# Kernel optimization log

Measured on AMD Instinct MI355X. Metric: run time of the kernel, lower is better.

The kernel has to match this reference:

```python
"""One inference step (prompt group + sample group, shared weights) of a 2-layer hybrid
autoregressive decoder trunk.

Layer i uses token mixer (i mod 2): even layers = causal multi-scale pooling mixer
(PoolFormer style, 4 channel groups, trailing windows 2/4/8/16, cumulative-sum form,
mean minus self, per-group linear map, per-channel scale); odd layers = sliding-window
(128) grouped-query attention with learned per-head sinks (gpt-oss style) and rotary
positions, computed in banded 128-query blocks. Every layer is a macaron sandwich:
  x += 1/2 * SwiGLU(RMSNorm(x)); x += Mixer(RMSNorm(x)); x += 1/2 * SwiGLU(RMSNorm(x))
followed at the end of the trunk by one final RMSNorm.

Inputs
  x_prompt   (BATCH, SEQ, D_MODEL)             positions 0..SEQ-1
  x_sample   (DEC_BATCH, DEC_SEQ, D_MODEL)     positions PAST_LEN..PAST_LEN+DEC_SEQ-1
  state_pool (N_POOL_LAYERS, DEC_BATCH, 15, D_MODEL)   last 15 normalised mixer-input rows
  cache_k    (N_ATTN_LAYERS, DEC_BATCH, 128, 4, 64)    last 128 rotated keys (window buffer)
  cache_v    (N_ATTN_LAYERS, DEC_BATCH, 128, 4, 64)    last 128 values (window buffer)
  weights (see setup_inputs)
Output tuple
  y_prompt        (BATCH, SEQ, D_MODEL)
  y_sample        (DEC_BATCH, DEC_SEQ, D_MODEL)
  new_pool_prompt (N_POOL_LAYERS, BATCH, 15, D_MODEL)
  new_pool_sample (N_POOL_LAYERS, DEC_BATCH, 15, D_MODEL)
  new_k_prompt    (N_ATTN_LAYERS, BATCH, 128, 4, 64)
  new_v_prompt    (N_ATTN_LAYERS, BATCH, 128, 4, 64)
  new_k_sample    (N_ATTN_LAYERS, DEC_BATCH, 128, 4, 64)
  new_v_sample    (N_ATTN_LAYERS, DEC_BATCH, 128, 4, 64)
with N_POOL_LAYERS = ceil(DEPTH/2), N_ATTN_LAYERS = floor(DEPTH/2).
"""
import jax, jax.numpy as jnp
from jax import lax

D_MODEL = 1024
BATCH = 8
SEQ = 2048
DEPTH = 2
DEC_BATCH = 128
DEC_SEQ = 8
PAST_LEN = 8192

N_MIXERS = 2
POOL_WINDOWS = (2, 4, 8, 16)
N_POOL_GROUPS = 4
POOL_GROUP_DIM = D_MODEL // N_POOL_GROUPS
POOL_PREFIX = max(POOL_WINDOWS) - 1
N_HEADS = 16
N_KV_HEADS = 4
HEAD_DIM = 64
GROUP = N_HEADS // N_KV_HEADS
WINDOW = 128
ROPE_THETA = 10000.0
D_FF = 2816
Q_DIM = N_HEADS * HEAD_DIM
KV_DIM = N_KV_HEADS * HEAD_DIM
QKV_DIM = Q_DIM + 2 * KV_DIM
RMS_EPS = 1e-6
NEG_INF = -1e30


def rmsnorm(x, g):
    xf = x.astype(jnp.float32)
    y = xf * lax.rsqrt(jnp.mean(xf * xf, axis=-1, keepdims=True) + RMS_EPS)
    return (y * g.astype(jnp.float32)).astype(x.dtype)


def half_ffn(x, g, w_in, w_out):
    h = rmsnorm(x, g) @ w_in
    gate, up = h[..., :D_FF], h[..., D_FF:]
    return x + 0.5 * ((jax.nn.silu(gate) * up) @ w_out)


def pool_mix(u, prefix, start_pos, w, scale):
    """Causal multi-scale pooling: per group mean over trailing window minus self.
    u (B,T,D) normalised input, prefix (B,15,D) previous rows, start_pos = position of u[:,0]."""
    T = u.shape[1]
    P = POOL_PREFIX
    ext = jnp.concatenate([prefix.astype(u.dtype), u], axis=1)
    c = jnp.cumsum(ext.astype(jnp.float32), axis=1)
    c = jnp.pad(c, ((0, 0), (1, 0), (0, 0)))
    n_seen = start_pos + jnp.arange(T) + 1
    outs = []
    for gi, wg in enumerate(POOL_WINDOWS):
        sl = slice(gi * POOL_GROUP_DIM, (gi + 1) * POOL_GROUP_DIM)
        s = c[:, P + 1:P + T + 1, sl] - c[:, P + 1 - wg:P + T + 1 - wg, sl]
        cnt = jnp.minimum(n_seen, wg).astype(jnp.float32)[:, None]
        p = s / cnt - u[..., sl].astype(jnp.float32)
        outs.append(jnp.einsum("btc,cd->btd", p, w[gi].astype(jnp.float32)))
    y = jnp.concatenate(outs, axis=-1) * scale.astype(jnp.float32)
    return y.astype(u.dtype), ext[:, -P:]


def rope(x, pos):
    half = HEAD_DIM // 2
    inv = ROPE_THETA ** (-jnp.arange(half, dtype=jnp.float32) / half)
    ang = pos.astype(jnp.float32)[:, None] * inv[None, :]
    cos = jnp.cos(ang)[:, None, :]
    sin = jnp.sin(ang)[:, None, :]
    xf = x.astype(jnp.float32)
    x1, x2 = xf[..., :half], xf[..., half:]
    return jnp.concatenate([x1 * cos - x2 * sin, x2 * cos + x1 * sin], axis=-1).astype(x.dtype)


def project_qkv(u, pos, w_qkv, b_qkv):
    h = u @ w_qkv + b_qkv
    lead = u.shape[:-1]
    q = h[..., :Q_DIM].reshape(*lead, N_HEADS, HEAD_DIM)
    k = h[..., Q_DIM:Q_DIM + KV_DIM].reshape(*lead, N_KV_HEADS, HEAD_DIM)
    v = h[..., Q_DIM + KV_DIM:].reshape(*lead, N_KV_HEADS, HEAD_DIM)
    return rope(q, pos), rope(k, pos), v


def band_mask(qpos, kpos):
    d = qpos[..., :, None] - kpos[..., None, :]
    return (d >= 0) & (d < WINDOW) & (kpos[..., None, :] >= 0)


def attend_with_sinks(q, k, v, mask, sinks):
    s = jnp.einsum("...qhgd,...khd->...hgqk", q, k).astype(jnp.float32) * (HEAD_DIM ** -0.5)
    s = jnp.where(mask, s, NEG_INF)
    sink = sinks.astype(jnp.float32).reshape(N_KV_HEADS, GROUP, 1, 1)
    m = jnp.maximum(jnp.max(s, axis=-1, keepdims=True), sink)
    e = jnp.exp(s - m)
    p = e / (jnp.sum(e, axis=-1, keepdims=True) + jnp.exp(sink - m))
    return jnp.einsum("...hgqk,...khd->...qhgd", p.astype(v.dtype), v)


def swa_prompt(u, w_qkv, b_qkv, w_o, b_o, sinks):
    B, T, _ = u.shape
    nb = T // WINDOW
    pos = jnp.arange(T)
    q, k, v = project_qkv(u, pos, w_qkv, b_qkv)
    qb = q.reshape(B, nb, WINDOW, N_KV_HEADS, GROUP, HEAD_DIM)
    pad = jnp.zeros((B, WINDOW, N_KV_HEADS, HEAD_DIM), k.dtype)
    kb = jnp.concatenate([pad, k], axis=1).reshape(B, nb + 1, WINDOW, N_KV_HEADS, HEAD_DIM)
    vb = jnp.concatenate([pad, v], axis=1).reshape(B, nb + 1, WINDOW, N_KV_HEADS, HEAD_DIM)
    kband = jnp.concatenate([kb[:, :-1], kb[:, 1:]], axis=2)
    vband = jnp.concatenate([vb[:, :-1], vb[:, 1:]], axis=2)
    qpos = pos.reshape(nb, WINDOW)
    kpos = jnp.arange(nb)[:, None] * WINDOW - WINDOW + jnp.arange(2 * WINDOW)[None, :]
    mask = band_mask(qpos, kpos)[None, :, None, None]
    o = attend_with_sinks(qb, kband, vband, mask, sinks).reshape(B, T, Q_DIM)
    return o @ w_o + b_o, k[:, -WINDOW:], v[:, -WINDOW:]


def swa_sample(u, k_buf, v_buf, w_qkv, b_qkv, w_o, b_o, sinks):
    B, T, _ = u.shape
    pos = PAST_LEN + jnp.arange(T)
    q, k, v = project_qkv(u, pos, w_qkv, b_qkv)
    kk = jnp.concatenate([k_buf.astype(k.dtype), k], axis=1)
    vv = jnp.concatenate([v_buf.astype(v.dtype), v], axis=1)
    kpos = PAST_LEN - WINDOW + jnp.arange(WINDOW + T)
    mask = band_mask(pos, kpos)[None, None, None]
    qg = q.reshape(B, T, N_KV_HEADS, GROUP, HEAD_DIM)
    o = attend_with_sinks(qg, kk, vv, mask, sinks).reshape(B, T, Q_DIM)
    return o @ w_o + b_o, kk[:, -WINDOW:], vv[:, -WINDOW:]


def setup_inputs(seed: int = 0) -> dict:
    key = jax.random.key(seed)
    ks = jax.random.split(key, 24)
    f32 = jnp.float32
    n_pool = (DEPTH + 1) // 2
    n_attn = DEPTH // 2
    nrm = lambda k, s: jax.random.normal(k, s, f32)
    return {
        "x_prompt": nrm(ks[0], (BATCH, SEQ, D_MODEL)),
        "x_sample": nrm(ks[1], (DEC_BATCH, DEC_SEQ, D_MODEL)),
        "state_pool": nrm(ks[2], (n_pool, DEC_BATCH, POOL_PREFIX, D_MODEL)),
        "cache_k": nrm(ks[3], (n_attn, DEC_BATCH, WINDOW, N_KV_HEADS, HEAD_DIM)),
        "cache_v": nrm(ks[4], (n_attn, DEC_BATCH, WINDOW, N_KV_HEADS, HEAD_DIM)),
        "norm_ffn1": 1.0 + 0.05 * nrm(ks[5], (DEPTH, D_MODEL)),
        "ffn1_w_in": nrm(ks[6], (DEPTH, D_MODEL, 2 * D_FF)) * D_MODEL ** -0.5,
        "ffn1_w_out": nrm(ks[7], (DEPTH, D_FF, D_MODEL)) * D_FF ** -0.5,
        "norm_mix": 1.0 + 0.05 * nrm(ks[8], (DEPTH, D_MODEL)),
        "norm_ffn2": 1.0 + 0.05 * nrm(ks[9], (DEPTH, D_MODEL)),
        "ffn2_w_in": nrm(ks[10], (DEPTH, D_MODEL, 2 * D_FF)) * D_MODEL ** -0.5,
        "ffn2_w_out": nrm(ks[11], (DEPTH, D_FF, D_MODEL)) * D_FF ** -0.5,
        "pool_w": nrm(ks[12], (n_pool, N_POOL_GROUPS, POOL_GROUP_DIM, POOL_GROUP_DIM)) * POOL_GROUP_DIM ** -0.5,
        "pool_scale": 1.0 + 0.05 * nrm(ks[13], (n_pool, D_MODEL)),
        "attn_w_qkv": nrm(ks[14], (n_attn, D_MODEL, QKV_DIM)) * D_MODEL ** -0.5,
        "attn_b_qkv": 0.02 * nrm(ks[15], (n_attn, QKV_DIM)),
        "attn_w_o": nrm(ks[16], (n_attn, Q_DIM, D_MODEL)) * Q_DIM ** -0.5,
        "attn_b_o": 0.02 * nrm(ks[17], (n_attn, D_MODEL)),
        "attn_sinks": nrm(ks[18], (n_attn, N_HEADS)),
        "norm_final": 1.0 + 0.05 * nrm(ks[19], (D_MODEL,)),
    }


def reference(x_prompt, x_sample, state_pool, cache_k, cache_v,
              norm_ffn1, ffn1_w_in, ffn1_w_out, norm_mix, norm_ffn2, ffn2_w_in, ffn2_w_out,
              pool_w, pool_scale, attn_w_qkv, attn_b_qkv, attn_w_o, attn_b_o, attn_sinks,
              norm_final):
    xp, xs = x_prompt, x_sample
    pool_p, pool_s, kp_l, vp_l, ks_l, vs_l = [], [], [], [], [], []
    for i in range(DEPTH):
        xp = half_ffn(xp, norm_ffn1[i], ffn1_w_in[i], ffn1_w_out[i])
        xs = half_ffn(xs, norm_ffn1[i], ffn1_w_in[i], ffn1_w_out[i])
        up = rmsnorm(xp, norm_mix[i])
        us = rmsnorm(xs, norm_mix[i])
        j = i // N_MIXERS
        if i % N_MIXERS == 0:
            zeros = jnp.zeros((up.shape[0], POOL_PREFIX, D_MODEL), up.dtype)
            yp, sp = pool_mix(up, zeros, 0, pool_w[j], pool_scale[j])
            ys, ss = pool_mix(us, state_pool[j], PAST_LEN, pool_w[j], pool_scale[j])
            pool_p.append(sp)
            pool_s.append(ss)
        else:
            yp, kp, vp = swa_prompt(up, attn_w_qkv[j], attn_b_qkv[j], attn_w_o[j], attn_b_o[j], attn_sinks[j])
            ys, kn, vn = swa_sample(us, cache_k[j], cache_v[j], attn_w_qkv[j], attn_b_qkv[j],
                                    attn_w_o[j], attn_b_o[j], attn_sinks[j])
            kp_l.append(kp)
            vp_l.append(vp)
            ks_l.append(kn)
            vs_l.append(vn)
        xp = xp + yp
        xs = xs + ys
        xp = half_ffn(xp, norm_ffn2[i], ffn2_w_in[i], ffn2_w_out[i])
        xs = half_ffn(xs, norm_ffn2[i], ffn2_w_in[i], ffn2_w_out[i])
    y_prompt = rmsnorm(xp, norm_final)
    y_sample = rmsnorm(xs, norm_final)
    new_pool_prompt = jnp.stack(pool_p)
    new_pool_sample = jnp.stack(pool_s)
    new_k_prompt = jnp.stack(kp_l)
    new_v_prompt = jnp.stack(vp_l)
    new_k_sample = jnp.stack(ks_l)
    new_v_sample = jnp.stack(vs_l)
    return (y_prompt, y_sample, new_pool_prompt, new_pool_sample,
            new_k_prompt, new_v_prompt, new_k_sample, new_v_sample)
```

## Files before the change

kernel.hip:

```cpp
#include <hip/hip_runtime.h>
#include <cstdio>
#include <cstdint>

#ifndef PHMASK
#define PHMASK 255
#endif
#ifndef PROBE_NULL_EPI
#define PROBE_NULL_EPI 0
#endif
#ifndef DUP_MASK
#define DUP_MASK 0
#endif
#ifndef MK_ONE_LAUNCH
#define MK_ONE_LAUNCH 1
#endif

constexpr int DM = 1024, DFF = 2816, NPB = 8, TPS = 2048, MP = NPB * TPS, NSB = 128, TSS = 8, MS = NSB * TSS, MT = MP + MS;
constexpr int QKVN = 1536, NHEAD = 16, NKV = 4, HD = 64, KVD = 256;
constexpr int PAST = 8192;
constexpr float RMS_EPS = 1e-6f;
constexpr float LOG2E = 1.4426950408889634f;
constexpr float QSCALE = 0.125f * LOG2E;
constexpr size_t O_Y = 0;
constexpr size_t O_POOLP = (size_t)MT * DM;
// ... 58 lines not shown
#pragma unroll
        for (int ai = 0; ai < 2; ++ai)
#pragma unroll
            for (int m = 0; m < 4; ++m) sq[ai][m] = *(const f32x4*)(ssq + (size_t)(row0 + ai * HALF + m * 16) * 4);
#pragma unroll
        for (int ai = 0; ai < 2; ++ai)
#pragma unroll
            for (int m = 0; m < 4; ++m) {
                const int row = row0 + ai * HALF + m * 16;
                const float rs = rstd_of(sq[ai][m]);
                unsigned w[4];
#pragma unroll
                for (int n = 0; n < 2; ++n) {
                    float o[4];
#pragma unroll
                    for (int i = 0; i < 4; ++i) { const float g = acc[ai][0][m][n][i] * rs, up = acc[ai][1][m][n][i] * rs;
                        const float e = __builtin_amdgcn_exp2f(-g * LOG2E); o[i] = g * __builtin_amdgcn_rcpf(1.0f + e) * up; }
                    w[2 * n] = cvt_pk_bf16(o[0], o[1]); w[2 * n + 1] = cvt_pk_bf16(o[2], o[3]);
                }
                *(u32x4*)(H + (size_t)row * DFF + col0) = (u32x4){w[0], w[1], w[2], w[3]};
            }
    }
};
struct EpiRes {
    static constexpr bool PERM = false, AFTER_DRAIN = false;
    const float* xold_lo; const float* xold_hi; float* xnew; bf16_t* xb; float* ssq; const float* bias; float accs;
    __device__ __forceinline__ void operator()(const f32x4 (&acc)[2][2][4][2], const Unit& u, int wr, int wc, int fr, int fq, PG8_LAS unsigned char* xl, int tid) const {
        if (xnew == nullptr) return;
        const int row0 = u.pm * BM + wr * 64 + fr, col0 = u.pn * BM + wc * 32 + 4 * fq;
        PG8_LAS float* scr = (PG8_LAS float*)xl;
        f32x4 bv[2][2];
#pragma unroll
        for (int bj = 0; bj < 2; ++bj)
#pragma unroll
            for (int n = 0; n < 2; ++n) bv[bj][n] = bias ? *(const f32x4*)(bias + col0 + bj * HALF + n * 16) : (f32x4){0.f, 0.f, 0.f, 0.f};
#pragma unroll
        for (int ai = 0; ai < 2; ++ai) {
            f32x4 xo[4][2][2];
#pragma unroll
            for (int m = 0; m < 4; ++m) {
                const int row = row0 + ai * HALF + m * 16;
                const float* xp = (row < MP) ? xold_lo + (size_t)row * DM + col0 : xold_hi + (size_t)(row - MP) * DM + col0;
#pragma unroll
                for (int bj = 0; bj < 2; ++bj)
#pragma unroll
                    for (int n = 0; n < 2; ++n) xo[m][bj][n] = *(const f32x4*)(xp + bj * HALF + n * 16);
            }
#pragma unroll
            for (int m = 0; m < 4; ++m) {
                const int row = row0 + ai * HALF + m * 16;
                float* xn = xnew + (size_t)row * DM + col0; bf16_t* xbp = xb + (size_t)row * DM + col0;
                float sm = 0.f;
#pragma unroll
                for (int bj = 0; bj < 2; ++bj)
#pragma unroll
                    for (int n = 0; n < 2; ++n) {
                        const f32x4 v = xo[m][bj][n] + acc[ai][bj][m][n] * accs + bv[bj][n];
                        *(f32x4*)(xn + bj * HALF + n * 16) = v;
                        *(u32x2*)(xbp + bj * HALF + n * 16) = (u32x2){cvt_pk_bf16(v[0], v[1]), cvt_pk_bf16(v[2], v[3])};
                        sm += (v[0] * v[0] + v[1] * v[1]) + (v[2] * v[2] + v[3] * v[3]);
                    }
                { const int ln = fr + 16 * fq; sm += xor_shfl(sm, ln, 16); sm += xor_shfl(sm, ln, 32); }
                if (fq == 0) scr[(ai * HALF + wr * 64 + m * 16 + fr) * 4 + wc] = sm;
            }
            asm volatile("" ::: "memory");
        }
        asm volatile("s_waitcnt lgkmcnt(0)" ::: "memory"); __builtin_amdgcn_s_barrier(); asm volatile("" ::: "memory");
        if (tid < BM) { const f32x4 p = *(const PG8_LAS f32x4*)(scr + tid * 4); ssq[(size_t)(u.pm * BM + tid) * 4 + u.pn] = (p[0] + p[1]) + (p[2] + p[3]); }
    }
};
struct EpiSlab {
    static constexpr bool PERM = false, AFTER_DRAIN = false;
    float* slab;
    __device__ __forceinline__ void operator()(const f32x4 (&acc)[2][2][4][2], const Unit& u, int wr, int wc, int fr, int fq, PG8_LAS unsigned char* xl, int tid) const {
        const int unit = u.ks * 16 + (u.pm - 64) * 4 + u.pn;
        f32x4* dst = (f32x4*)slab + (size_t)unit * 32 * 512 + tid;
#pragma unroll
        for (int ai = 0; ai < 2; ++ai)
#pragma unroll
            for (int bj = 0; bj < 2; ++bj)
#pragma unroll
                for (int m = 0; m < 4; ++m)
#pragma unroll
                    for (int n = 0; n < 2; ++n) dst[(size_t)(ai * 16 + bj * 8 + m * 2 + n) * 512] = acc[ai][bj][m][n];
    }
};
struct EpiQKV {
    static constexpr bool PERM = true, AFTER_DRAIN = false;
    bf16_t* Q; bf16_t* K; bf16_t* V; const float* ssq; const float* bias; const float* rope; float* out;
// ... 285 lines not shown
            else XB_SPIN(xb_ld(&bar[XB_TOPGEN]) == tg, bar);
            __builtin_amdgcn_fence(__ATOMIC_ACQUIRE, "agent");
            xb_add(&bar[XB_XGEN(b.x)], 1u);
            asm volatile("s_waitcnt vmcnt(0)" ::: "memory");
        } else {
            XB_SPIN(xb_ld(&bar[XB_XGEN(b.x)]) == gen, bar);
            __builtin_amdgcn_fence(__ATOMIC_ACQUIRE, "agent");
            asm volatile("s_waitcnt vmcnt(0)" ::: "memory");
        }
    }
    __syncthreads();
}

struct Frame {
    LAS unsigned char* lds;
    int tid, lane, wave, vcu, G;
};
__device__ __forceinline__ float wave_sum(float v, int lane) {
#pragma unroll
    for (int o = 1; o < 64; o <<= 1) v += pg8::xor_shfl(v, lane, o);
    return v;
}

__device__ __forceinline__ void transpose_item(const float* W, int ldw, bf16* WT, int K, int drow0, int scol0, int k0, const float* kscale, const float* nscale, float cscale, LAS float* scr, int lane) {
    const float ns = nscale ? nscale[drow0 + (lane & 31)] * cscale : cscale;
#pragma unroll 8
    for (int i = 0; i < 32; ++i) { const int kk = 2 * i + (lane >> 5); float w = W[(size_t)(k0 + kk) * ldw + scol0 + (lane & 31)] * ns; if (kscale) w *= kscale[k0 + kk]; scr[kk * 33 + (lane & 31)] = w; }
    LDS_WAIT(); asm volatile("" ::: "memory");
    const int c = lane & 7;
#pragma unroll
    for (int j = 0; j < 4; ++j) { const int n = (lane >> 3) + 8 * j; const LAS float* s = scr + (8 * c) * 33 + n;
        v4u o; o.x = pk2(s[0 * 33], s[1 * 33]); o.y = pk2(s[2 * 33], s[3 * 33]); o.z = pk2(s[4 * 33], s[5 * 33]); o.w = pk2(s[6 * 33], s[7 * 33]);
        *(GAS v4u*)(WT + (size_t)(drow0 + n) * K + k0 + 8 * c) = o; }
    LDS_WAIT(); asm volatile("" ::: "memory");
}
struct Args { const float* in[20]; float* out; unsigned char* ws; int ph_lo, ph_hi; };
typedef const __attribute__((address_space(4))) Args* ArgsP;
struct Ptrs {
    ArgsP ap;
#define PTR_ACC(name, idx) __device__ __forceinline__ const float* name() const { return ap->in[idx]; }
    PTR_ACC(xp, 0) PTR_ACC(xs, 1) PTR_ACC(spool, 2) PTR_ACC(ck, 3) PTR_ACC(cv, 4) PTR_ACC(n1, 5) PTR_ACC(w1in, 6) PTR_ACC(w1out, 7) PTR_ACC(nmix, 8) PTR_ACC(n2, 9)
    PTR_ACC(w2in, 10) PTR_ACC(w2out, 11) PTR_ACC(poolw, 12) PTR_ACC(pscale, 13) PTR_ACC(wqkv, 14) PTR_ACC(bqkv, 15) PTR_ACC(wo, 16) PTR_ACC(bo, 17) PTR_ACC(sinks, 18) PTR_ACC(nfin, 19)
#undef PTR_ACC
    __device__ __forceinline__ float* out() const { return ap->out; }
    __device__ __forceinline__ unsigned char* ws() const { return ap->ws; }
};
__device__ __forceinline__ void p0_prologue(const Frame& F, const Ptrs& P) {
    LAS float* scr = (LAS float*)(F.lds + RING_OFF + F.wave * 16384);
    const int gw = F.vcu * NWAVES + F.wave, NGW = F.G * NWAVES;
    constexpr int I_W1 = (DM / 64) * (2 * DFF / 32), I_W2 = (DFF / 64) * (DM / 32), I_FFN = I_W1 + I_W2;
    constexpr int I_QKV = (DM / 64) * (QKVN / 32), I_WO = (DM / 64) * (DM / 32), I_POOL = 4 * 4 * 8;
    constexpr int NITEMS = 4 * I_FFN + I_QKV + I_WO + I_POOL;
    for (int it = gw; it < NITEMS; it += NGW) {
        int r = it;
        if (r < 4 * I_FFN) {
            const int f = r / I_FFN; r -= f * I_FFN; const int layer = f >> 1, second = f & 1;
            const float* win = (second ? P.w2in() : P.w1in()) + (size_t)layer * DM * 2 * DFF;
            const float* wout = (second ? P.w2out() : P.w1out()) + (size_t)layer * DFF * DM;
            const float* gn = (second ? P.n2() : P.n1()) + layer * DM;
            if (r < I_W1) { const int nblk = 2 * DFF / 32, kb = r / nblk, nb = r % nblk, j = 32 * nb;
                const int scol = ((j >> 7) & 1) * DFF + (j >> 8) * 128 + (j & 127);
                transpose_item(win, 2 * DFF, (bf16*)(P.ws() + WS_W1 + f * W1_BYTES), DM, j, scol, 64 * kb, gn, nullptr, 1.0f, scr, F.lane);
            } else { r -= I_W1; const int nblk = DM / 32, kb = r / nblk, nb = r % nblk;
                transpose_item(wout, DM, (bf16*)(P.ws() + WS_W2 + f * W2_BYTES), DFF, 32 * nb, 32 * nb, 64 * kb, nullptr, nullptr, 0.5f, scr, F.lane); }
            continue;
        }
        r -= 4 * I_FFN;
        if (r < I_QKV) { const int nblk = QKVN / 32, kb = r / nblk, nb = r % nblk, j = 32 * nb;
            const int scol = (j >> 8) * 256 + ((j >> 5) & 3) * 64 + ((j >> 7) & 1) * 32;
            transpose_item(P.wqkv(), QKVN, (bf16*)(P.ws() + WS_WQKV), DM, j, scol, 64 * kb, P.nmix() + DM, nullptr, 1.0f, scr, F.lane); continue; }
        r -= I_QKV;
        if (r < I_WO) { const int nblk = DM / 32, kb = r / nblk, nb = r % nblk;
            transpose_item(P.wo(), DM, (bf16*)(P.ws() + WS_WO), DM, 32 * nb, 32 * nb, 64 * kb, nullptr, nullptr, 1.0f, scr, F.lane); continue; }
        r -= I_WO;
        { const int gi = r >> 5, kb = (r >> 3) & 3, nb = r & 7;
            transpose_item(P.poolw() + (size_t)gi * 65536, 256, (bf16*)(P.ws() + WS_WPOOL), 256, gi * 256 + 32 * nb, 32 * nb, 64 * kb, nullptr, P.pscale(), 1.0f, scr, F.lane); }
    }
    {
        float* rope = (float*)(P.ws() + WS_ROPE);
        const double r1 = 1.0 / sqrt(sqrt(sqrt(10.0)));
        for (int e = (F.vcu * NWAVES * 64) + F.tid; e < (TPS + TSS) * 32; e += F.G * NWAVES * 64) {
            const int pidx = e >> 5, d = e & 31; const int pos = pidx < TPS ? pidx : PAST + (pidx - TPS);
            double inv = 1.0; for (int i = 0; i < d; ++i) inv *= r1;
            double turns = (double)pos * inv * 0.15915494309189535; turns -= floor(turns);
            const float a = (float)(turns * 6.283185307179586);
            rope[2 * e] = cosf(a); rope[2 * e + 1] = sinf(a);
        }
    }
    {
        bf16* XB = (bf16*)(P.ws() + WS_XB); float* SSQ = (float*)(P.ws() + WS_SSQ);
        for (int m = gw; m < MT; m += NGW) {
            const float* xrow = (m < MP) ? P.xp() + (size_t)m * DM : P.xs() + (size_t)(m - MP) * DM;
            const GAS f32x4* xr = (const GAS f32x4*)xrow + F.lane;
            f32x4 v[4]; float s = 0.f;
#pragma unroll
            for (int j = 0; j < 4; ++j) { v[j] = xr[64 * j]; s += (v[j][0] * v[j][0] + v[j][1] * v[j][1]) + (v[j][2] * v[j][2] + v[j][3] * v[j][3]); }
            s = wave_sum(s, F.lane);
            GAS unsigned long long* o8 = (GAS unsigned long long*)(XB + (size_t)m * DM) + F.lane;
#pragma unroll
            for (int j = 0; j < 4; ++j) o8[64 * j] = (unsigned long long)pk2(v[j][0], v[j][1]) | ((unsigned long long)pk2(v[j][2], v[j][3]) << 32);
            if (F.lane < 4) SSQ[(size_t)m * 4 + F.lane] = (F.lane == 0) ? s : 0.f;
        }
    }
}

template <int WG, int NROWS>
__device__ __forceinline__ void pool_rows(const float* X, int r0, int tpos0, const float* hist_raw  , bool hist_x, const LAS float* rs  ,
                                          f32x2 g, int c0, bf16* Pm, float* np_out  , int np_t0) {
    f32x2 h[16];
#pragma unroll
    for (int k = 0; k < 16; ++k) h[k] = (f32x2){0.f, 0.f};
    if (hist_x) {
#pragma unroll
        for (int k = 1; k < 16; ++k) { const f32x2 x = *(const f32x2*)(X + (size_t)(r0 - 16 + k) * DM + c0); h[k] = x * rs[k - 1] * g; }
    } else if (hist_raw) {
#pragma unroll
        for (int k = 1; k < 16; ++k) h[k] = *(const f32x2*)(hist_raw + (size_t)(k - 1) * DM + c0);
    }
    for (int blk = 0; blk < (NROWS + 15) / 16; ++blk) {
#pragma unroll
        for (int k = 0; k < 16; ++k) {
            if (blk * 16 + k < NROWS) {
                const int lr = blk * 16 + k, row = r0 + lr, tpos = tpos0 + lr;
                const f32x2 x = *(const f32x2*)(X + (size_t)row * DM + c0);
                const f32x2 u = x * rs[15 + lr] * g;
                h[k] = u;
                f32x2 s = u;
#pragma unroll
                for (int j = 1; j < WG; ++j) s += h[(k - j) & 15];
                const int cnt = (tpos + 1 < WG) ? tpos + 1 : WG;
                const f32x2 p = s * (1.0f / (float)cnt) - u;
                *(unsigned*)(Pm + (size_t)row * DM + c0) = pk2(p[0], p[1]);
                if (tpos >= np_t0) *(f32x2*)(np_out + (size_t)(tpos - np_t0) * DM + c0) = u;
            }
        }
    }
}
template <int NROWS>
__device__ __forceinline__ void pool_unit(const Frame& F, const Ptrs& P, int r0, int tpos0, const float* hist_raw, bool hist_x, float* np_out, int np_t0) {
    const float* X = P.out() + O_Y; const float* SSQ = (const float*)(P.ws() + WS_SSQ); bf16* Pm = (bf16*)(P.ws() + WS_P);
    LAS float* rs = (LAS float*)(F.lds + RING_OFF);
    __syncthreads();
    if (F.tid < 15 + NROWS) { const int row = r0 - 15 + F.tid; rs[F.tid] = (F.tid >= 15 || hist_x) ? pg8::row_rstd(SSQ, row) : 0.f; }
    __syncthreads();
    const int c0 = 2 * F.tid; const f32x2 g = *(const f32x2*)(P.nmix() + c0);
    const int gi = F.tid >> 7;
    if (gi == 0) pool_rows<2, NROWS>(X, r0, tpos0, hist_raw, hist_x, rs, g, c0, Pm, np_out, np_t0);
    else if (gi == 1) pool_rows<4, NROWS>(X, r0, tpos0, hist_raw, hist_x, rs, g, c0, Pm, np_out, np_t0);
    else if (gi == 2) pool_rows<8, NROWS>(X, r0, tpos0, hist_raw, hist_x, rs, g, c0, Pm, np_out, np_t0);
    else pool_rows<16, NROWS>(X, r0, tpos0, hist_raw, hist_x, rs, g, c0, Pm, np_out, np_t0);
}
__device__ __forceinline__ void pool_phase(const Frame& F, const Ptrs& P) {
    for (int u = F.vcu; u < MP / 64; u += F.G) {
        const int r0 = u * 64, b = r0 >> 11, t0 = r0 & (TPS - 1);
        pool_unit<64>(F, P, r0, t0, nullptr, t0 > 0, P.out() + O_POOLP + (size_t)b * 15 * DM, TPS - 15);
    }
    for (int b = F.vcu; b < NSB; b += F.G) {
        const float* sp = P.spool() + (size_t)b * 15 * DM; float* np = P.out() + O_POOLS + (size_t)b * 15 * DM;
        for (int e = F.tid; e < 7 * DM / 4; e += NWAVES * 64) ((f32x4*)np)[e] = ((const f32x4*)(sp + 8 * DM))[e];
        pool_unit<8>(F, P, MP + b * TSS, PAST, sp, false, np, PAST - 7);
    }
}

// ... 159 lines not shown
__device__ __forceinline__ void attn_phase(const Frame& F, const Ptrs& P) {
    const bf16* Q = (const bf16*)(P.ws() + WS_Q); const bf16* K = (const bf16*)(P.ws() + WS_K); const bf16* V = (const bf16*)(P.ws() + WS_V); bf16* O = (bf16*)(P.ws() + WS_O);
    constexpr int NPU = NPB * NKV * 32;
    const int per = (NPU + F.G - 1) / F.G;
    for (int i = 0; i < per; ++i) { const int u = F.vcu * per + i; if (u < NPU) prompt_unit(F, u >> 7, (u >> 5) & 3, u & 31, Q, K, V, O, P.sinks()); }
    __syncthreads();
    LAS float* wsf = (LAS float*)(F.lds + RING_OFF + LDS_WS) + F.wave * 64;
    const int gw = F.vcu * NWAVES + F.wave, NGW = F.G * NWAVES;
    for (int u = gw; u < NSB * NKV; u += NGW) sample_unit(F.lane, u >> 2, u & 3, Q, K, V, P.ck(), P.cv(), O, P.sinks(), wsf);
    {
        constexpr int PER_B = 120 * KVD / 4;
        const int gt = F.vcu * NWAVES * 64 + F.tid, NT = F.G * NWAVES * 64;
        for (int e = gt; e < 2 * NSB * PER_B; e += NT) {
            const int which = e / (NSB * PER_B), r = e - which * (NSB * PER_B), b = r / PER_B, w = r - b * PER_B;
            const f32x4* src = (const f32x4*)(which ? P.cv() : P.ck()) + (size_t)b * (128 * KVD / 4) + (8 * KVD / 4) + w;
            f32x4* dst = (f32x4*)(P.out() + (which ? O_VS : O_KS)) + (size_t)b * (128 * KVD / 4) + w;
            *dst = *src;
        }
    }
}
}

__device__ __forceinline__ void final_phase(const Frame& F, const Ptrs& P) {
    float* X = P.out() + O_Y; const float* SSQ = (const float*)(P.ws() + WS_SSQ);
    const int gw = F.vcu * NWAVES + F.wave, NGW = F.G * NWAVES;
    f32x4 gv[4];
#pragma unroll
    for (int j = 0; j < 4; ++j) gv[j] = ((const f32x4*)P.nfin())[64 * j + F.lane];
    for (int m = gw; m < MT; m += NGW) {
        const float rs = pg8::row_rstd(SSQ, m);
        f32x4* xr = (f32x4*)(X + (size_t)m * DM) + F.lane;
#pragma unroll
        for (int j = 0; j < 4; ++j) xr[64 * j] = xr[64 * j] * rs * gv[j];
    }
}

__device__ __forceinline__ void fix_phase(const Frame& F, const Ptrs& P, const float* xold_s  , float accs) {
    const f32x4* slab4 = (const f32x4*)(P.ws() + WS_SLAB);
    float* X = P.out() + O_Y; bf16* XB = (bf16*)(P.ws() + WS_XB); float* SSQ = (float*)(P.ws() + WS_SSQ);
    LAS float* scr = (LAS float*)(F.lds + RING_OFF);
    const int wid = F.wave, wr = wid >> 2, wc = wid & 3, fr = F.lane & 15, fq = F.lane >> 4;
    for (int u = F.vcu; u < 128; u += F.G) {
        const int t = u >> 3, rg = u & 7, ai = rg >> 2, m = rg & 3, pn = t & 3;
        f32x4 sum[2][2];
#pragma unroll
        for (int bj = 0; bj < 2; ++bj)
#pragma unroll
            for (int n = 0; n < 2; ++n) sum[bj][n] = (f32x4){0.f, 0.f, 0.f, 0.f};
#pragma unroll 4
        for (int sp = 0; sp < NSPLIT; ++sp) {
            const f32x4* sl = slab4 + ((size_t)(sp * 16 + t) * 32 + ai * 16 + m * 2) * 512 + F.tid;
#pragma unroll
            for (int bj = 0; bj < 2; ++bj)
#pragma unroll
                for (int n = 0; n < 2; ++n) sum[bj][n] += sl[(size_t)(bj * 8 + n) * 512];
        }
        const int srow = (t >> 2) * 256 + ai * 128 + wr * 64 + m * 16 + fr, row = MP + srow, col0 = pn * 256 + wc * 32 + 4 * fq;
        const float* xo = xold_s + (size_t)srow * DM + col0; float* xn = X + (size_t)row * DM + col0; bf16* xbp = XB + (size_t)row * DM + col0;
        float sm = 0.f;
#pragma unroll
        for (int bj = 0; bj < 2; ++bj)
#pragma unroll
            for (int n = 0; n < 2; ++n) {
                const f32x4 v = *(const f32x4*)(xo + bj * 128 + n * 16) + sum[bj][n] * accs;
                *(f32x4*)(xn + bj * 128 + n * 16) = v;
                *(v2u*)(xbp + bj * 128 + n * 16) = (v2u){pg8::cvt_pk_bf16(v[0], v[1]), pg8::cvt_pk_bf16(v[2], v[3])};
                sm += (v[0] * v[0] + v[1] * v[1]) + (v[2] * v[2] + v[3] * v[3]);
            }
        sm += pg8::xor_shfl(sm, F.lane, 16); sm += pg8::xor_shfl(sm, F.lane, 32);
        __syncthreads();
        if (fq == 0) scr[(wr * 16 + fr) * 4 + wc] = sm;
        __syncthreads();
        if (F.tid < 32) { const f32x4 p = *(const LAS f32x4*)(scr + F.tid * 4); const int r2 = MP + (t >> 2) * 256 + ai * 128 + (F.tid >> 4) * 64 + m * 16 + (F.tid & 15);
            SSQ[(size_t)r2 * 4 + pn] = (p[0] + p[1]) + (p[2] + p[3]); }
    }
}

constexpr int NPHASES = 19;
__global__ void __launch_bounds__(NWAVES * 64, 2) mk_fwd(Args args) {
    extern __shared__ __attribute__((aligned(16))) unsigned char lds_raw[];
    {
        LAS unsigned char* l0 = (LAS unsigned char*)lds_raw;
        for (int u = threadIdx.x; u < (LDS_BYTES - LDSCTL_OFF) / 4; u += NWAVES * 64) ((LAS unsigned*)(l0 + LDSCTL_OFF))[u] = 0u;
        __syncthreads();
    }
    const int lo = args.ph_lo, hi = args.ph_hi;
    const int wave0 = __builtin_amdgcn_readfirstlane(threadIdx.x >> 6);
    if (hi - lo > 1) (void)xcd_barrier_post((unsigned*)(args.ws + WS_CTL) + CW_BAR, (volatile LAS unsigned*)((LAS unsigned char*)lds_raw + MISC_OFF) + 8);
    for (int it = 2 * lo; it < 2 * hi; ++it) {
        const int ph = it >> 1; const bool dup = (it & 1) != 0;
        if (dup && !((DUP_MASK >> ph) & 1)) continue;
        int wv_ = wave0; asm volatile("" : "+s"(wv_));
        unsigned z_ = 0u; asm volatile("" : "+v"(z_));
        int tid = wv_ * 64 + (int)__builtin_amdgcn_mbcnt_hi(~0u, __builtin_amdgcn_mbcnt_lo(~0u, z_)); asm volatile("" : "+v"(tid));
        int bx = blockIdx.x, G = gridDim.x; asm volatile("" : "+s"(bx), "+s"(G));
        ArgsP ap = (ArgsP)__builtin_amdgcn_kernarg_segment_ptr(); asm volatile("" : "+s"(ap));
        Frame F;
        F.lds = (LAS unsigned char*)lds_raw;
        F.tid = tid; F.lane = tid & 63; F.wave = __builtin_amdgcn_readfirstlane(tid >> 6);
        F.G = G; F.vcu = (G % 8 == 0) ? (bx % 8) * (G / 8) + bx / 8 : bx;
        Ptrs P; P.ap = ap;
        unsigned char* ws = P.ws();
        bf16* XB = (bf16*)(ws + WS_XB); bf16* Hb = (bf16*)(ws + WS_H); float* SSQ = (float*)(ws + WS_SSQ);
        float* X = P.out() + O_Y;
        const int kind = (ph < 16) ? (int)((0x1876321321543210ull >> (4 * ph)) & 15ull) : (int)((0x932u >> (4 * (ph - 16))) & 15u);
        const int f = (ph < 4) ? 0 : (ph < 9) ? 1 : (ph < 12) ? 2 : 3;
        if (kind == 0 && (PHMASK & 1)) {
            p0_prologue(F, P);
        } else if (kind == 1 && (PHMASK & 2)) {
            pg8::Gemm g{XB, (const bf16*)(ws + WS_W1 + f * W1_BYTES), MT, 2 * DFF, DM, DM, DM, 0};
            pg8::StaticOrder S; S.init(MT, 2 * DFF, F.G, bx);
            pg8::EpiSwiglu E{(dup && PROBE_NULL_EPI) ? nullptr : Hb, SSQ};
            pg8::gemm_phase<pg8::EpiSwiglu, pg8::StaticOrder, true, true>(F.lds + RING_OFF, g, S, E, F.tid);
        } else if ((kind == 2 || kind == 5 || kind == 8) && (PHMASK & 4)) {
            pg8::Gemm g; pg8::EpiRes E; int mrows = MT;
            E.xold_lo = X; E.xold_hi = X + (size_t)MP * DM; E.xnew = X; E.xb = XB; E.ssq = SSQ; E.bias = nullptr; E.accs = dup ? 0.f : 1.f;
            if (kind == 5) { g = pg8::Gemm{(const bf16*)(ws + WS_P), (const bf16*)(ws + WS_WPOOL), MT, DM, 256, DM, 256, 256}; }
            else if (kind == 8) { g = pg8::Gemm{(const bf16*)(ws + WS_O), (const bf16*)(ws + WS_WO), MT, DM, DM, DM, DM, 0}; E.bias = dup ? nullptr : P.bo(); }
            else { g = pg8::Gemm{Hb, (const bf16*)(ws + WS_W2 + f * W2_BYTES), MP, DM, DFF, DFF, DFF, 0}; mrows = MP;
                if (f == 0) { E.xold_lo = P.xp(); E.accs = 1.f; } }
            if (dup && PROBE_NULL_EPI) E.xnew = nullptr;
            pg8::StaticOrder S; S.init(mrows, DM, F.G, bx);
            pg8::gemm_phase<pg8::EpiRes, pg8::StaticOrder, true, true>(F.lds + RING_OFF, g, S, E, F.tid);
            if (kind == 2) {
                pg8::Gemm g2{Hb, (const bf16*)(ws + WS_W2 + f * W2_BYTES), MT, DM, 256, DFF, DFF, 0};
                pg8::SplitOrder S2{bx, 16 * NSPLIT};
                pg8::EpiSlab E2{(float*)(ws + WS_SLAB)};
                int tid2 = F.tid; asm volatile("" : "+v"(tid2));
                pg8::gemm_phase<pg8::EpiSlab, pg8::SplitOrder, true, true>(F.lds + RING_OFF, g2, S2, E2, tid2);
            }
        } else if (kind == 3 && (PHMASK & 128)) {
            fix_phase(F, P, (f == 0) ? P.xs() : X + (size_t)MP * DM, (dup && f != 0) ? 0.f : 1.f);
        } else if (kind == 4 && (PHMASK & 8)) {
            pool_phase(F, P);
        } else if (kind == 6 && (PHMASK & 16)) {
            pg8::Gemm g{XB, (const bf16*)(ws + WS_WQKV), MT, QKVN, DM, DM, DM, 0};
            pg8::StaticOrder S; S.init(MT, QKVN, F.G, bx);
            pg8::EpiQKV E{(bf16*)(ws + WS_Q), (bf16*)(ws + WS_K), (bf16*)(ws + WS_V), SSQ, P.bqkv(), (const float*)(ws + WS_ROPE), P.out()};
            pg8::gemm_phase<pg8::EpiQKV, pg8::StaticOrder, true, true>(F.lds + RING_OFF, g, S, E, F.tid);
        } else if (kind == 7 && (PHMASK & 32)) {
            att::attn_phase(F, P);
        } else if (kind == 9 && (PHMASK & 64)) {
            final_phase(F, P);
        }
        {
            ArgsP aq = (ArgsP)__builtin_amdgcn_kernarg_segment_ptr(); asm volatile("" : "+s"(aq));
            const int hi2 = aq->ph_hi, lo2 = aq->ph_lo;
            if ((it + 1 < 2 * hi2 - 1 || (DUP_MASK >> (hi2 - 1)) & 1) && hi2 - lo2 > 1) {
                XcdBarrier b2; b2.bar = (unsigned*)(aq->ws + WS_CTL) + CW_BAR; b2.x = xb_xcc_id(); b2.st = (volatile LAS unsigned*)((LAS unsigned char*)lds_raw + MISC_OFF) + 8;
                xcd_barrier(b2);
            }
        }
    }
}

// ... 25 lines not shown
```

Baseline: 1.806 ms.

## Keep residual stream in bf16 only and widen weight-transpose prologue tiles

Removes the fp32 residual copy of x. The residual epilogues, the fix phase, the pool mixer and the final RMSNorm now read and update the bf16 activation buffer directly, cutting the fp32 read and write of the residual in every residual phase. The weight transpose in the prologue is rewritten to handle 64x64 tiles with vectorized loads and a swizzled LDS layout. The initial norm pass is batched over four rows per wave. The trade is that residual accumulation now rounds to bf16 at every layer, which risks accuracy drift.

```diff
diff --git a/kernel.hip b/kernel.hip
--- a/kernel.hip
+++ b/kernel.hip
@@ -104,11 +104,12 @@
             }
     }
 };
+__device__ __forceinline__ f32x4 bf4_to_f32(const u32x2 w) { return (f32x4){__builtin_bit_cast(float, w.x << 16), __builtin_bit_cast(float, w.x & 0xffff0000u), __builtin_bit_cast(float, w.y << 16), __builtin_bit_cast(float, w.y & 0xffff0000u)}; }
 struct EpiRes {
     static constexpr bool PERM = false, AFTER_DRAIN = false;
-    const float* xold_lo; const float* xold_hi; float* xnew; bf16_t* xb; float* ssq; const float* bias; float accs;
+    bf16_t* xb; float* ssq; const float* bias; float accs;
     __device__ __forceinline__ void operator()(const f32x4 (&acc)[2][2][4][2], const Unit& u, int wr, int wc, int fr, int fq, PG8_LAS unsigned char* xl, int tid) const {
-        if (xnew == nullptr) return;
+        if (xb == nullptr) return;
         const int row0 = u.pm * BM + wr * 64 + fr, col0 = u.pn * BM + wc * 32 + 4 * fq;
         PG8_LAS float* scr = (PG8_LAS float*)xl;
         f32x4 bv[2][2];
@@ -116,37 +117,34 @@
         for (int bj = 0; bj < 2; ++bj)
 #pragma unroll
             for (int n = 0; n < 2; ++n) bv[bj][n] = bias ? *(const f32x4*)(bias + col0 + bj * HALF + n * 16) : (f32x4){0.f, 0.f, 0.f, 0.f};
-#pragma unroll
-        for (int ai = 0; ai < 2; ++ai) {
-            f32x4 xo[4][2][2];
+        u32x2 xo[2][4][2][2];
+#pragma unroll
+        for (int ai = 0; ai < 2; ++ai)
 #pragma unroll
             for (int m = 0; m < 4; ++m) {
-                const int row = row0 + ai * HALF + m * 16;
-                const float* xp = (row < MP) ? xold_lo + (size_t)row * DM + col0 : xold_hi + (size_t)(row - MP) * DM + col0;
+                const bf16_t* xp = xb + (size_t)(row0 + ai * HALF + m * 16) * DM + col0;
 #pragma unroll
                 for (int bj = 0; bj < 2; ++bj)
 #pragma unroll
-                    for (int n = 0; n < 2; ++n) xo[m][bj][n] = *(const f32x4*)(xp + bj * HALF + n * 16);
-            }
+                    for (int n = 0; n < 2; ++n) xo[ai][m][bj][n] = *(const u32x2*)(xp + bj * HALF + n * 16);
+            }
+#pragma unroll
+        for (int ai = 0; ai < 2; ++ai)
 #pragma unroll
             for (int m = 0; m < 4; ++m) {
-                const int row = row0 + ai * HALF + m * 16;
-                float* xn = xnew + (size_t)row * DM + col0; bf16_t* xbp = xb + (size_t)row * DM + col0;
+                bf16_t* xp = xb + (size_t)(row0 + ai * HALF + m * 16) * DM + col0;
                 float sm = 0.f;
 #pragma unroll
                 for (int bj = 0; bj < 2; ++bj)
 #pragma unroll
                     for (int n = 0; n < 2; ++n) {
-                        const f32x4 v = xo[m][bj][n] + acc[ai][bj][m][n] * accs + bv[bj][n];
-                        *(f32x4*)(xn + bj * HALF + n * 16) = v;
-                        *(u32x2*)(xbp + bj * HALF + n * 16) = (u32x2){cvt_pk_bf16(v[0], v[1]), cvt_pk_bf16(v[2], v[3])};
+                        const f32x4 v = bf4_to_f32(xo[ai][m][bj][n]) + acc[ai][bj][m][n] * accs + bv[bj][n];
+                        *(u32x2*)(xp + bj * HALF + n * 16) = (u32x2){cvt_pk_bf16(v[0], v[1]), cvt_pk_bf16(v[2], v[3])};
                         sm += (v[0] * v[0] + v[1] * v[1]) + (v[2] * v[2] + v[3] * v[3]);
                     }
                 { const int ln = fr + 16 * fq; sm += xor_shfl(sm, ln, 16); sm += xor_shfl(sm, ln, 32); }
                 if (fq == 0) scr[(ai * HALF + wr * 64 + m * 16 + fr) * 4 + wc] = sm;
             }
-            asm volatile("" ::: "memory");
-        }
         asm volatile("s_waitcnt lgkmcnt(0)" ::: "memory"); __builtin_amdgcn_s_barrier(); asm volatile("" ::: "memory");
         if (tid < BM) { const f32x4 p = *(const PG8_LAS f32x4*)(scr + tid * 4); ssq[(size_t)(u.pm * BM + tid) * 4 + u.pn] = (p[0] + p[1]) + (p[2] + p[3]); }
     }
@@ -478,16 +476,34 @@
     return v;
 }
 
-__device__ __forceinline__ void transpose_item(const float* W, int ldw, bf16* WT, int K, int drow0, int scol0, int k0, const float* kscale, const float* nscale, float cscale, LAS float* scr, int lane) {
-    const float ns = nscale ? nscale[drow0 + (lane & 31)] * cscale : cscale;
-#pragma unroll 8
-    for (int i = 0; i < 32; ++i) { const int kk = 2 * i + (lane >> 5); float w = W[(size_t)(k0 + kk) * ldw + scol0 + (lane & 31)] * ns; if (kscale) w *= kscale[k0 + kk]; scr[kk * 33 + (lane & 31)] = w; }
+__device__ __forceinline__ void transpose_item64(const float* W, int ldw, bf16* WT, int K, int drow0, int scolA, int scolB, int k0, const float* kscale, const float* nscale, float cscale, LAS unsigned char* T, int lane) {
+    const int kq = lane >> 4, nq = lane & 15;
+    const float* src = W + (size_t)(k0 + 4 * kq) * ldw + ((nq < 8) ? scolA + 4 * nq : scolB + 4 * (nq - 8));
+    f32x4 v[4][4];
+#pragma unroll
+    for (int j = 0; j < 4; ++j)
+#pragma unroll
+        for (int i = 0; i < 4; ++i) v[j][i] = *(const f32x4*)(src + (size_t)(16 * j + i) * ldw);
+    f32x4 ns = (f32x4){cscale, cscale, cscale, cscale};
+    if (nscale) ns = *(const f32x4*)(nscale + drow0 + 4 * nq) * cscale;
+#pragma unroll
+    for (int j = 0; j < 4; ++j) {
+        f32x4 ks = (f32x4){1.f, 1.f, 1.f, 1.f};
+        if (kscale) ks = *(const f32x4*)(kscale + k0 + 16 * j + 4 * kq);
+#pragma unroll
+        for (int c = 0; c < 4; ++c) {
+            const float sc = ns[c];
+            v2u pk; pk.x = pk2(v[j][0][c] * ks[0] * sc, v[j][1][c] * ks[1] * sc); pk.y = pk2(v[j][2][c] * ks[2] * sc, v[j][3][c] * ks[3] * sc);
+            const int n = 4 * nq + c, ch = (2 * j + (kq >> 1)) ^ (nq & 7);
+            *(LAS v2u*)(T + n * 128 + ch * 16 + (kq & 1) * 8) = pk;
+        }
+    }
     LDS_WAIT(); asm volatile("" ::: "memory");
-    const int c = lane & 7;
-#pragma unroll
-    for (int j = 0; j < 4; ++j) { const int n = (lane >> 3) + 8 * j; const LAS float* s = scr + (8 * c) * 33 + n;
-        v4u o; o.x = pk2(s[0 * 33], s[1 * 33]); o.y = pk2(s[2 * 33], s[3 * 33]); o.z = pk2(s[4 * 33], s[5 * 33]); o.w = pk2(s[6 * 33], s[7 * 33]);
-        *(GAS v4u*)(WT + (size_t)(drow0 + n) * K + k0 + 8 * c) = o; }
+    const int c8 = lane & 7;
+#pragma unroll
+    for (int jj = 0; jj < 8; ++jj) { const int n = (lane >> 3) + 8 * jj;
+        const v4u o = *(const LAS v4u*)(T + n * 128 + ((c8 ^ ((n >> 2) & 7)) * 16));
+        *(GAS v4u*)(WT + (size_t)(drow0 + n) * K + k0 + 8 * c8) = o; }
     LDS_WAIT(); asm volatile("" ::: "memory");
 }
 struct Args { const float* in[20]; float* out; unsigned char* ws; int ph_lo, ph_hi; };
@@ -502,38 +518,39 @@
     __device__ __forceinline__ unsigned char* ws() const { return ap->ws; }
 };
 __device__ __forceinline__ void p0_prologue(const Frame& F, const Ptrs& P) {
-    LAS float* scr = (LAS float*)(F.lds + RING_OFF + F.wave * 16384);
+    LAS unsigned char* T = F.lds + RING_OFF + F.wave * 8192;
     const int gw = F.vcu * NWAVES + F.wave, NGW = F.G * NWAVES;
-    constexpr int I_W1 = (DM / 64) * (2 * DFF / 32), I_W2 = (DFF / 64) * (DM / 32), I_FFN = I_W1 + I_W2;
-    constexpr int I_QKV = (DM / 64) * (QKVN / 32), I_WO = (DM / 64) * (DM / 32), I_POOL = 4 * 4 * 8;
+    constexpr int I_W1 = (DM / 64) * (2 * DFF / 64), I_W2 = (DFF / 64) * (DM / 64), I_FFN = I_W1 + I_W2;
+    constexpr int I_QKV = (DM / 64) * (QKVN / 64), I_WO = (DM / 64) * (DM / 64), I_POOL = 4 * 4 * 4;
     constexpr int NITEMS = 4 * I_FFN + I_QKV + I_WO + I_POOL;
+    unsigned char* ws = P.ws();
     for (int it = gw; it < NITEMS; it += NGW) {
         int r = it;
         if (r < 4 * I_FFN) {
             const int f = r / I_FFN; r -= f * I_FFN; const int layer = f >> 1, second = f & 1;
-            const float* win = (second ? P.w2in() : P.w1in()) + (size_t)layer * DM * 2 * DFF;
-            const float* wout = (second ? P.w2out() : P.w1out()) + (size_t)layer * DFF * DM;
-            const float* gn = (second ? P.n2() : P.n1()) + layer * DM;
-            if (r < I_W1) { const int nblk = 2 * DFF / 32, kb = r / nblk, nb = r % nblk, j = 32 * nb;
+            if (r < I_W1) { const int nblk = 2 * DFF / 64, kb = r / nblk, nb = r % nblk, j = 64 * nb;
+                const float* win = (second ? P.w2in() : P.w1in()) + (size_t)layer * DM * 2 * DFF;
+                const float* gn = (second ? P.n2() : P.n1()) + layer * DM;
                 const int scol = ((j >> 7) & 1) * DFF + (j >> 8) * 128 + (j & 127);
-                transpose_item(win, 2 * DFF, (bf16*)(P.ws() + WS_W1 + f * W1_BYTES), DM, j, scol, 64 * kb, gn, nullptr, 1.0f, scr, F.lane);
-            } else { r -= I_W1; const int nblk = DM / 32, kb = r / nblk, nb = r % nblk;
-                transpose_item(wout, DM, (bf16*)(P.ws() + WS_W2 + f * W2_BYTES), DFF, 32 * nb, 32 * nb, 64 * kb, nullptr, nullptr, 0.5f, scr, F.lane); }
+                transpose_item64(win, 2 * DFF, (bf16*)(ws + WS_W1 + f * W1_BYTES), DM, j, scol, scol + 32, 64 * kb, gn, nullptr, 1.0f, T, F.lane);
+            } else { r -= I_W1; const int nblk = DM / 64, kb = r / nblk, nb = r % nblk;
+                const float* wout = (second ? P.w2out() : P.w1out()) + (size_t)layer * DFF * DM;
+                transpose_item64(wout, DM, (bf16*)(ws + WS_W2 + f * W2_BYTES), DFF, 64 * nb, 64 * nb, 64 * nb + 32, 64 * kb, nullptr, nullptr, 0.5f, T, F.lane); }
             continue;
         }
         r -= 4 * I_FFN;
-        if (r < I_QKV) { const int nblk = QKVN / 32, kb = r / nblk, nb = r % nblk, j = 32 * nb;
+        if (r < I_QKV) { const int nblk = QKVN / 64, kb = r / nblk, nb = r % nblk, j = 64 * nb;
             const int scol = (j >> 8) * 256 + ((j >> 5) & 3) * 64 + ((j >> 7) & 1) * 32;
-            transpose_item(P.wqkv(), QKVN, (bf16*)(P.ws() + WS_WQKV), DM, j, scol, 64 * kb, P.nmix() + DM, nullptr, 1.0f, scr, F.lane); continue; }
+            transpose_item64(P.wqkv(), QKVN, (bf16*)(ws + WS_WQKV), DM, j, scol, scol + 64, 64 * kb, P.nmix() + DM, nullptr, 1.0f, T, F.lane); continue; }
         r -= I_QKV;
-        if (r < I_WO) { const int nblk = DM / 32, kb = r / nblk, nb = r % nblk;
-            transpose_item(P.wo(), DM, (bf16*)(P.ws() + WS_WO), DM, 32 * nb, 32 * nb, 64 * kb, nullptr, nullptr, 1.0f, scr, F.lane); continue; }
+        if (r < I_WO) { const int nblk = DM / 64, kb = r / nblk, nb = r % nblk;
+            transpose_item64(P.wo(), DM, (bf16*)(ws + WS_WO), DM, 64 * nb, 64 * nb, 64 * nb + 32, 64 * kb, nullptr, nullptr, 1.0f, T, F.lane); continue; }
         r -= I_WO;
-        { const int gi = r >> 5, kb = (r >> 3) & 3, nb = r & 7;
-            transpose_item(P.poolw() + (size_t)gi * 65536, 256, (bf16*)(P.ws() + WS_WPOOL), 256, gi * 256 + 32 * nb, 32 * nb, 64 * kb, nullptr, P.pscale(), 1.0f, scr, F.lane); }
+        { const int gi = r >> 4, kb = (r >> 2) & 3, nb = r & 3;
+            transpose_item64(P.poolw() + (size_t)gi * 65536, 256, (bf16*)(ws + WS_WPOOL), 256, gi * 256 + 64 * nb, 64 * nb, 64 * nb + 32, 64 * kb, nullptr, P.pscale(), 1.0f, T, F.lane); }
     }
     {
-        float* rope = (float*)(P.ws() + WS_ROPE);
+        float* rope = (float*)(ws + WS_ROPE);
         const double r1 = 1.0 / sqrt(sqrt(sqrt(10.0)));
         for (int e = (F.vcu * NWAVES * 64) + F.tid; e < (TPS + TSS) * 32; e += F.G * NWAVES * 64) {
             const int pidx = e >> 5, d = e & 31; const int pos = pidx < TPS ? pidx : PAST + (pidx - TPS);
@@ -544,31 +561,36 @@
         }
     }
     {
-        bf16* XB = (bf16*)(P.ws() + WS_XB); float* SSQ = (float*)(P.ws() + WS_SSQ);
-        for (int m = gw; m < MT; m += NGW) {
-            const float* xrow = (m < MP) ? P.xp() + (size_t)m * DM : P.xs() + (size_t)(m - MP) * DM;
-            const GAS f32x4* xr = (const GAS f32x4*)xrow + F.lane;
-            f32x4 v[4]; float s = 0.f;
-#pragma unroll
-            for (int j = 0; j < 4; ++j) { v[j] = xr[64 * j]; s += (v[j][0] * v[j][0] + v[j][1] * v[j][1]) + (v[j][2] * v[j][2] + v[j][3] * v[j][3]); }
-            s = wave_sum(s, F.lane);
-            GAS unsigned long long* o8 = (GAS unsigned long long*)(XB + (size_t)m * DM) + F.lane;
-#pragma unroll
-            for (int j = 0; j < 4; ++j) o8[64 * j] = (unsigned long long)pk2(v[j][0], v[j][1]) | ((unsigned long long)pk2(v[j][2], v[j][3]) << 32);
-            if (F.lane < 4) SSQ[(size_t)m * 4 + F.lane] = (F.lane == 0) ? s : 0.f;
+        bf16* XB = (bf16*)(ws + WS_XB); float* SSQ = (float*)(ws + WS_SSQ);
+        const float* xp = P.xp(); const float* xs = P.xs();
+        for (int m0 = 4 * gw; m0 < MT; m0 += 4 * NGW) {
+            f32x4 v[4][4];
+#pragma unroll
+            for (int r = 0; r < 4; ++r) { const int m = m0 + r; const float* xrow = (m < MP) ? xp + (size_t)m * DM : xs + (size_t)(m - MP) * DM;
+#pragma unroll
+                for (int j = 0; j < 4; ++j) v[r][j] = ((const GAS f32x4*)xrow)[64 * j + F.lane]; }
+#pragma unroll
+            for (int r = 0; r < 4; ++r) { const int m = m0 + r; float sq = 0.f;
+#pragma unroll
+                for (int j = 0; j < 4; ++j) sq += (v[r][j][0] * v[r][j][0] + v[r][j][1] * v[r][j][1]) + (v[r][j][2] * v[r][j][2] + v[r][j][3] * v[r][j][3]);
+                sq = wave_sum(sq, F.lane);
+                GAS unsigned long long* o8 = (GAS unsigned long long*)(XB + (size_t)m * DM) + F.lane;
+#pragma unroll
+                for (int j = 0; j < 4; ++j) o8[64 * j] = (unsigned long long)pk2(v[r][j][0], v[r][j][1]) | ((unsigned long long)pk2(v[r][j][2], v[r][j][3]) << 32);
+                if (F.lane < 4) SSQ[(size_t)m * 4 + F.lane] = (F.lane == 0) ? sq : 0.f; }
         }
     }
 }
 
 template <int WG, int NROWS>
-__device__ __forceinline__ void pool_rows(const float* X, int r0, int tpos0, const float* hist_raw  , bool hist_x, const LAS float* rs  ,
+__device__ __forceinline__ void pool_rows(const bf16* X, int r0, int tpos0, const float* hist_raw  , bool hist_x, const LAS float* rs  ,
                                           f32x2 g, int c0, bf16* Pm, float* np_out  , int np_t0) {
     f32x2 h[16];
 #pragma unroll
     for (int k = 0; k < 16; ++k) h[k] = (f32x2){0.f, 0.f};
     if (hist_x) {
 #pragma unroll
-        for (int k = 1; k < 16; ++k) { const f32x2 x = *(const f32x2*)(X + (size_t)(r0 - 16 + k) * DM + c0); h[k] = x * rs[k - 1] * g; }
+        for (int k = 1; k < 16; ++k) { const unsigned w = *(const unsigned*)(X + (size_t)(r0 - 16 + k) * DM + c0); const f32x2 x = (f32x2){__builtin_bit_cast(float, w << 16), __builtin_bit_cast(float, w & 0xffff0000u)}; h[k] = x * rs[k - 1] * g; }
     } else if (hist_raw) {
 #pragma unroll
         for (int k = 1; k < 16; ++k) h[k] = *(const f32x2*)(hist_raw + (size_t)(k - 1) * DM + c0);
@@ -578,7 +600,7 @@
         for (int k = 0; k < 16; ++k) {
             if (blk * 16 + k < NROWS) {
                 const int lr = blk * 16 + k, row = r0 + lr, tpos = tpos0 + lr;
-                const f32x2 x = *(const f32x2*)(X + (size_t)row * DM + c0);
+                const unsigned w = *(const unsigned*)(X + (size_t)row * DM + c0); const f32x2 x = (f32x2){__builtin_bit_cast(float, w << 16), __builtin_bit_cast(float, w & 0xffff0000u)};
                 const f32x2 u = x * rs[15 + lr] * g;
                 h[k] = u;
                 f32x2 s = u;
@@ -594,7 +616,7 @@
 }
 template <int NROWS>
 __device__ __forceinline__ void pool_unit(const Frame& F, const Ptrs& P, int r0, int tpos0, const float* hist_raw, bool hist_x, float* np_out, int np_t0) {
-    const float* X = P.out() + O_Y; const float* SSQ = (const float*)(P.ws() + WS_SSQ); bf16* Pm = (bf16*)(P.ws() + WS_P);
+    const bf16* X = (const bf16*)(P.ws() + WS_XB); const float* SSQ = (const float*)(P.ws() + WS_SSQ); bf16* Pm = (bf16*)(P.ws() + WS_P);
     LAS float* rs = (LAS float*)(F.lds + RING_OFF);
     __syncthreads();
     if (F.tid < 15 + NROWS) { const int row = r0 - 15 + F.tid; rs[F.tid] = (F.tid >= 15 || hist_x) ? pg8::row_rstd(SSQ, row) : 0.f; }
@@ -800,26 +822,38 @@
 }
 
 __device__ __forceinline__ void final_phase(const Frame& F, const Ptrs& P) {
-    float* X = P.out() + O_Y; const float* SSQ = (const float*)(P.ws() + WS_SSQ);
+    float* Y = P.out() + O_Y; const bf16* XB = (const bf16*)(P.ws() + WS_XB); const float* SSQ = (const float*)(P.ws() + WS_SSQ);
     const int gw = F.vcu * NWAVES + F.wave, NGW = F.G * NWAVES;
     f32x4 gv[4];
 #pragma unroll
     for (int j = 0; j < 4; ++j) gv[j] = ((const f32x4*)P.nfin())[64 * j + F.lane];
-    for (int m = gw; m < MT; m += NGW) {
-        const float rs = pg8::row_rstd(SSQ, m);
-        f32x4* xr = (f32x4*)(X + (size_t)m * DM) + F.lane;
-#pragma unroll
-        for (int j = 0; j < 4; ++j) xr[64 * j] = xr[64 * j] * rs * gv[j];
-    }
-}
-
-__device__ __forceinline__ void fix_phase(const Frame& F, const Ptrs& P, const float* xold_s  , float accs) {
+    for (int m0 = 4 * gw; m0 < MT; m0 += 4 * NGW) {
+        v2u w[4][4]; float rs[4];
+#pragma unroll
+        for (int r = 0; r < 4; ++r) { rs[r] = pg8::row_rstd(SSQ, m0 + r);
+#pragma unroll
+            for (int j = 0; j < 4; ++j) w[r][j] = ((const v2u*)(XB + (size_t)(m0 + r) * DM))[64 * j + F.lane]; }
+#pragma unroll
+        for (int r = 0; r < 4; ++r)
+#pragma unroll
+            for (int j = 0; j < 4; ++j) ((f32x4*)(Y + (size_t)(m0 + r) * DM))[64 * j + F.lane] = pg8::bf4_to_f32(w[r][j]) * rs[r] * gv[j];
+    }
+}
+
+__device__ __forceinline__ void fix_phase(const Frame& F, const Ptrs& P, float accs) {
     const f32x4* slab4 = (const f32x4*)(P.ws() + WS_SLAB);
-    float* X = P.out() + O_Y; bf16* XB = (bf16*)(P.ws() + WS_XB); float* SSQ = (float*)(P.ws() + WS_SSQ);
+    bf16* XB = (bf16*)(P.ws() + WS_XB); float* SSQ = (float*)(P.ws() + WS_SSQ);
     LAS float* scr = (LAS float*)(F.lds + RING_OFF);
     const int wid = F.wave, wr = wid >> 2, wc = wid & 3, fr = F.lane & 15, fq = F.lane >> 4;
     for (int u = F.vcu; u < 128; u += F.G) {
         const int t = u >> 3, rg = u & 7, ai = rg >> 2, m = rg & 3, pn = t & 3;
+        const int row = MP + (t >> 2) * 256 + ai * 128 + wr * 64 + m * 16 + fr, col0 = pn * 256 + wc * 32 + 4 * fq;
+        bf16* xbp = XB + (size_t)row * DM + col0;
+        v2u xo[2][2];
+#pragma unroll
+        for (int bj = 0; bj < 2; ++bj)
+#pragma unroll
+            for (int n = 0; n < 2; ++n) xo[bj][n] = *(const v2u*)(xbp + bj * 128 + n * 16);
         f32x4 sum[2][2];
 #pragma unroll
         for (int bj = 0; bj < 2; ++bj)
@@ -833,15 +867,12 @@
 #pragma unroll
                 for (int n = 0; n < 2; ++n) sum[bj][n] += sl[(size_t)(bj * 8 + n) * 512];
         }
-        const int srow = (t >> 2) * 256 + ai * 128 + wr * 64 + m * 16 + fr, row = MP + srow, col0 = pn * 256 + wc * 32 + 4 * fq;
-        const float* xo = xold_s + (size_t)srow * DM + col0; float* xn = X + (size_t)row * DM + col0; bf16* xbp = XB + (size_t)row * DM + col0;
         float sm = 0.f;
 #pragma unroll
         for (int bj = 0; bj < 2; ++bj)
 #pragma unroll
             for (int n = 0; n < 2; ++n) {
-                const f32x4 v = *(const f32x4*)(xo + bj * 128 + n * 16) + sum[bj][n] * accs;
-                *(f32x4*)(xn + bj * 128 + n * 16) = v;
+                const f32x4 v = pg8::bf4_to_f32(xo[bj][n]) + sum[bj][n] * accs;
                 *(v2u*)(xbp + bj * 128 + n * 16) = (v2u){pg8::cvt_pk_bf16(v[0], v[1]), pg8::cvt_pk_bf16(v[2], v[3])};
                 sm += (v[0] * v[0] + v[1] * v[1]) + (v[2] * v[2] + v[3] * v[3]);
             }
@@ -880,7 +911,6 @@
         Ptrs P; P.ap = ap;
         unsigned char* ws = P.ws();
         bf16* XB = (bf16*)(ws + WS_XB); bf16* Hb = (bf16*)(ws + WS_H); float* SSQ = (float*)(ws + WS_SSQ);
-        float* X = P.out() + O_Y;
         const int kind = (ph < 16) ? (int)((0x1876321321543210ull >> (4 * ph)) & 15ull) : (int)((0x932u >> (4 * (ph - 16))) & 15u);
         const int f = (ph < 4) ? 0 : (ph < 9) ? 1 : (ph < 12) ? 2 : 3;
         if (kind == 0 && (PHMASK & 1)) {
@@ -892,12 +922,12 @@
             pg8::gemm_phase<pg8::EpiSwiglu, pg8::StaticOrder, true, true>(F.lds + RING_OFF, g, S, E, F.tid);
         } else if ((kind == 2 || kind == 5 || kind == 8) && (PHMASK & 4)) {
             pg8::Gemm g; pg8::EpiRes E; int mrows = MT;
-            E.xold_lo = X; E.xold_hi = X + (size_t)MP * DM; E.xnew = X; E.xb = XB; E.ssq = SSQ; E.bias = nullptr; E.accs = dup ? 0.f : 1.f;
+            E.xb = XB; E.ssq = SSQ; E.bias = nullptr; E.accs = dup ? 0.f : 1.f;
             if (kind == 5) { g = pg8::Gemm{(const bf16*)(ws + WS_P), (const bf16*)(ws + WS_WPOOL), MT, DM, 256, DM, 256, 256}; }
             else if (kind == 8) { g = pg8::Gemm{(const bf16*)(ws + WS_O), (const bf16*)(ws + WS_WO), MT, DM, DM, DM, DM, 0}; E.bias = dup ? nullptr : P.bo(); }
             else { g = pg8::Gemm{Hb, (const bf16*)(ws + WS_W2 + f * W2_BYTES), MP, DM, DFF, DFF, DFF, 0}; mrows = MP;
-                if (f == 0) { E.xold_lo = P.xp(); E.accs = 1.f; } }
-            if (dup && PROBE_NULL_EPI) E.xnew = nullptr;
+            }
+            if (dup && PROBE_NULL_EPI) E.xb = nullptr;
             pg8::StaticOrder S; S.init(mrows, DM, F.G, bx);
             pg8::gemm_phase<pg8::EpiRes, pg8::StaticOrder, true, true>(F.lds + RING_OFF, g, S, E, F.tid);
             if (kind == 2) {
@@ -908,7 +938,7 @@
                 pg8::gemm_phase<pg8::EpiSlab, pg8::SplitOrder, true, true>(F.lds + RING_OFF, g2, S2, E2, tid2);
             }
         } else if (kind == 3 && (PHMASK & 128)) {
-            fix_phase(F, P, (f == 0) ? P.xs() : X + (size_t)MP * DM, (dup && f != 0) ? 0.f : 1.f);
+            fix_phase(F, P, dup ? 0.f : 1.f);
         } else if (kind == 4 && (PHMASK & 8)) {
             pool_phase(F, P);
         } else if (kind == 6 && (PHMASK & 16)) {
```

Result: faster. 1.568 ms (-13.2%).
